# Performance work log

Measured on AMD Instinct MI355X. Metric: run time of the kernel, lower is better.

## Reference

```python
import jax
import jax.numpy as jnp
from jax import lax

D_MODEL = 2048
BATCH = 2
SEQ = 4096
DEPTH = 4

GRID_W = 64
CTX_LEN = 256
N_MIXERS = 3
NORM_EPS = 1e-6

RW_HEAD = 64
RW_HEADS = D_MODEL // RW_HEAD
RW_DECAY_LORA = 96
RW_AAA_LORA = 96
RW_MV_LORA = 64
RW_GATE_LORA = 256
RW_GN_EPS = 64e-5

ATT_HEAD = 128
ATT_HEADS = D_MODEL // ATT_HEAD
GQA_KV_HEADS = 4
GQA_GROUP = ATT_HEADS // GQA_KV_HEADS
KV_DIM = GQA_KV_HEADS * ATT_HEAD
ROPE_THETA = 10000.0
Q_BLOCK = 128
NA_WIN_R = 8
NA_WIN_C = 16

D_FF = ((8 * D_MODEL // 3 + 255) // 256) * 256
CONV_W = 3


def rms_norm(x, g):
    xf = x.astype(jnp.float32)
    y = xf * lax.rsqrt(jnp.mean(xf * xf, axis=-1, keepdims=True) + NORM_EPS)
    return (y * g.astype(jnp.float32)).astype(x.dtype)


def modulate(h, shift, scale):
    return h * (1 + scale) + shift


def centred_shift(h):
    hp = jnp.pad(h, ((0, 0), (1, 1), (0, 0)))
    return 0.5 * (hp[:, :-2] + hp[:, 2:]) - h


def dwconv_seq(u, w, b):
    t = u.shape[1]
    p = CONV_W // 2
    up = jnp.pad(u, ((0, 0), (p, p), (0, 0)))
    y = b
    for j in range(CONV_W):
        y = y + up[:, j:j + t] * w[j]
    return y


def conv_ffn(h, w_up, conv_w, conv_b, w_down):
    u = dwconv_seq(h @ w_up, conv_w, conv_b)
    gate, val = jnp.split(u, 2, axis=-1)
    return (jax.nn.silu(gate) * val) @ w_down


def axial_rope(n_tok):
    t = jnp.arange(n_tok, dtype=jnp.int32)
    pos = jnp.stack([t // GRID_W, t % GRID_W], axis=-1).astype(jnp.float32)
    n_freq = ATT_HEAD // 4
    inv = ROPE_THETA ** (-jnp.arange(n_freq, dtype=jnp.float32) / n_freq)
    ang = pos[:, :, None] * inv
    return jnp.cos(ang), jnp.sin(ang)


def apply_rope(x, cos, sin):
    xf = x.astype(jnp.float32).reshape(x.shape[:-1] + (2, 2, ATT_HEAD // 4))
    x1, x2 = xf[..., 0, :], xf[..., 1, :]
    cs, sn = cos[None, :, None], sin[None, :, None]
    out = jnp.stack([x1 * cs - x2 * sn, x1 * sn + x2 * cs], axis=-2)
    return out.reshape(x.shape).astype(x.dtype)


def attend(q, k, v):
    s = jnp.einsum('bqhgd,bkhd->bhgqk', q, k, preferred_element_type=jnp.float32) * (ATT_HEAD ** -0.5)
    p = jax.nn.softmax(s, axis=-1).astype(v.dtype)
    return jnp.einsum('bhgqk,bkhd->bqhgd', p, v)


def gqa_mixer(hc, hl, w_qkv, q_g, k_g, w_o, cos, sin, need_ctx):
    b, n_lat, _ = hl.shape

    def proj(h):
        t = h.shape[1]
        q, k, v = jnp.split(h @ w_qkv, [D_MODEL, D_MODEL + KV_DIM], axis=-1)
        q = rms_norm(q.reshape(b, t, ATT_HEADS, ATT_HEAD), q_g)
        k = rms_norm(k.reshape(b, t, GQA_KV_HEADS, ATT_HEAD), k_g)
        return q, k, v.reshape(b, t, GQA_KV_HEADS, ATT_HEAD)

    ql, kl, vl = proj(hl)
    qc, kc, vc = proj(hc)
    ql = apply_rope(ql, cos, sin)
    kl = apply_rope(kl, cos, sin)
    keys = jnp.concatenate([kl, kc], axis=1)
    vals = jnp.concatenate([vl, vc], axis=1)
    nb = n_lat // Q_BLOCK
    qb = ql.reshape(b, nb, Q_BLOCK, GQA_KV_HEADS, GQA_GROUP, ATT_HEAD).swapaxes(0, 1)
    ob = lax.map(lambda qblk: attend(qblk, keys, vals), qb)
    out_l = ob.swapaxes(0, 1).reshape(b, n_lat, D_MODEL) @ w_o
    out_c = None
    if need_ctx:
        tc = hc.shape[1]
        oc = attend(qc.reshape(b, tc, GQA_KV_HEADS, GQA_GROUP, ATT_HEAD), kc, vc)
        out_c = oc.reshape(b, tc, D_MODEL) @ w_o
    return out_l, out_c


def na_mixer(hc, hl, w_qkv, q_g, k_g, rpb, w_o, need_ctx):
    b, n_lat, _ = hl.shape
    rows = n_lat // GRID_W
    kr = min(NA_WIN_R, rows)
    n_win = kr * NA_WIN_C
    scale = ATT_HEAD ** -0.5

    def proj(h):
        t = h.shape[1]
        q, k, v = jnp.split(h @ w_qkv, 3, axis=-1)
        shp = (b, t, ATT_HEADS, ATT_HEAD)
        return rms_norm(q.reshape(shp), q_g), rms_norm(k.reshape(shp), k_g), v.reshape(shp)

    ql, kl, vl = proj(hl)
    qc, kc, vc = proj(hc)
    grid = (b, rows, GRID_W, ATT_HEADS, ATT_HEAD)
    kg, vg = kl.reshape(grid), vl.reshape(grid)
    cols = jnp.arange(GRID_W)
    col_idx = jnp.clip(cols - NA_WIN_C // 2, 0, GRID_W - NA_WIN_C)[:, None] + jnp.arange(NA_WIN_C)
    rpb_c = rpb[:, :, col_idx - cols[:, None] + NA_WIN_C - 1]

    def row_block(args):
        r, q_r = args
        rs = jnp.clip(r - kr // 2, 0, rows - kr)
        k_win = lax.dynamic_slice_in_dim(kg, rs, kr, axis=1)[:, :, col_idx]
        v_win = lax.dynamic_slice_in_dim(vg, rs, kr, axis=1)[:, :, col_idx]
        bias = rpb_c[:, rs + jnp.arange(kr) - r + NA_WIN_R - 1]
        s_win = (jnp.einsum('bqhd,brqkhd->bhqrk', q_r, k_win, preferred_element_type=jnp.float32) * scale
                 + bias.transpose(0, 2, 1, 3)[None].astype(jnp.float32))
        s_ctx = jnp.einsum('bqhd,bkhd->bhqk', q_r, kc, preferred_element_type=jnp.float32) * scale
        p = jax.nn.softmax(jnp.concatenate([s_win.reshape(b, ATT_HEADS, GRID_W, n_win), s_ctx], axis=-1),
                           axis=-1).astype(v_win.dtype)
        return (jnp.einsum('bhqrk,brqkhd->bqhd', p[..., :n_win].reshape(s_win.shape), v_win)
                + jnp.einsum('bhqk,bkhd->bqhd', p[..., n_win:], vc))

    q_rows = ql.reshape(grid).swapaxes(0, 1)
    o = lax.map(row_block, (jnp.arange(rows), q_rows))
    out_l = o.swapaxes(0, 1).reshape(b, n_lat, D_MODEL) @ w_o
    out_c = None
    if need_ctx:
        tc = hc.shape[1]
        oc = attend(qc.reshape(b, tc, ATT_HEADS, 1, ATT_HEAD), kc, vc)
        out_c = oc.reshape(b, tc, D_MODEL) @ w_o
    return out_l, out_c


def to_heads(t):
    return t.reshape(t.shape[:-1] + (RW_HEADS, RW_HEAD)).astype(jnp.float32)


def dir_lora(z, p1, p2, act):
    return jnp.einsum('zbtl,zld->zbtd', act(jnp.einsum('btd,zdl->zbtl', z, p1)), p2)


def rwkv_stream(h, mu, w_rkv, w0, w1, w2, a0, a1, a2):
    xx = centred_shift(h)
    xm = h[None] + xx[None] * mu[:, None, None, :]
    r, k, v = jnp.einsum('pbtd,pde->pbte', xm[:3], w_rkv)
    wl = (w0[:, None, None] + dir_lora(xm[3], w1, w2, jnp.tanh)).astype(jnp.float32)
    decay = jnp.exp(-jnp.exp(-jax.nn.softplus(-wl) - 0.5))
    a = jax.nn.sigmoid((a0[:, None, None] + dir_lora(xm[4], a1, a2, lambda t: t)).astype(jnp.float32))
    return r, k, v, xm[2], xm[5], to_heads(decay), to_heads(a)


def wkv_scan(r, w, kk, a, k, v, s0, reverse, emit):
    def step(s, inp):
        r_t, w_t, kk_t, a_t, k_t, v_t = inp
        s_kk = jnp.einsum('bhvk,bhk->bhv', s, kk_t)
        s = (s * w_t[:, :, None, :] - s_kk[..., None] * (kk_t * a_t)[:, :, None, :]
             + v_t[..., None] * k_t[:, :, None, :])
        y = jnp.einsum('bhvk,bhk->bhv', s, r_t) if emit else None
        return s, y
    xs = tuple(jnp.moveaxis(t, 1, 0) for t in (r, w, kk, a, k, v))
    s_fin, ys = lax.scan(step, s0, xs, reverse=reverse)
    return s_fin, (jnp.moveaxis(ys, 0, 1) if emit else None)


def rwkv_time_mix(hc, hl, v_first, mu, w_rkv, w0, w1, w2, a0, a1, a2, g1, g2, k_k, k_a, r_k,
                  ln_g, ln_b, w_o, vres, need_ctx):
    feats = []
    firsts = []
    for n, h in enumerate((hc, hl)):
        r, k, v, xv, xg, decay, a = rwkv_stream(h, mu, w_rkv, w0, w1, w2, a0, a1, a2)
        if vres is None:
            firsts.append(v)
        else:
            v0, v1, v2 = vres
            v = v + (v_first[n] - v) * jax.nn.sigmoid(v0 + (xv @ v1) @ v2)
        kk = to_heads(k * k_k)
        kk = kk * lax.rsqrt(jnp.maximum(jnp.sum(kk * kk, axis=-1, keepdims=True), 1e-24))
        kd = to_heads(k)[None] * (1 + (a - 1) * to_heads(k_a))
        feats.append((to_heads(r), kk, to_heads(v), decay, a, kd, xg))
    if vres is None:
        v_first = (firsts[0], firsts[1])
    (rc, kkc, vc, dc, ac, kdc, xgc), (rl, kkl, vl, dl, al, kdl, xgl) = feats
    b = hl.shape[0]
    y_c = 0.0
    y_l = 0.0
    for d, rev in enumerate((False, True)):
        s0 = jnp.zeros((b, RW_HEADS, RW_HEAD, RW_HEAD), jnp.float32)
        s_c, yc_d = wkv_scan(rc, dc[d], kkc, ac[d], kdc[d], vc, s0, rev, need_ctx)
        _, yl_d = wkv_scan(rl, dl[d], kkl, al[d], kdl[d], vl, s_c, rev, True)
        y_l = y_l + yl_d
        if need_ctx:
            y_c = y_c + yc_d

    def readout(h, y, r, kd, v, xg):
        mean = jnp.mean(y, axis=-1, keepdims=True)
        var = jnp.mean(jnp.square(y - mean), axis=-1, keepdims=True)
        yn = (y - mean) * lax.rsqrt(var + RW_GN_EPS)
        bonus = jnp.sum(jnp.sum(r[None] * kd * r_k.astype(jnp.float32), axis=-1, keepdims=True), axis=0) * v
        o = (yn.reshape(h.shape) * ln_g + ln_b + bonus.reshape(h.shape)).astype(h.dtype)
        g = jax.nn.sigmoid(xg @ g1) @ g2
        return (o * g) @ w_o

    out_l = readout(hl, y_l, rl, kdl, vl, xgl)
    out_c = readout(hc, y_c, rc, kdc, vc, xgc) if need_ctx else None
    return out_l, out_c, v_first


def setup_inputs(seed: int = 0) -> dict:
    key = jax.random.key(seed)
    keys = jax.random.split(key, 48)
    ctr = [0]

    def nk():
        ctr[0] += 1
        return keys[ctr[0] - 1]

    def nrm(shape, std=1.0):
        return std * jax.random.normal(nk(), shape, jnp.float32)

    def uni(shape, lo, hi):
        return jax.random.uniform(nk(), shape, jnp.float32, lo, hi)

    d = D_MODEL
    f = D_FF
    n_a = len(range(0, DEPTH, N_MIXERS))
    n_b = len(range(1, DEPTH, N_MIXERS))
    n_c = len(range(2, DEPTH, N_MIXERS))
    n_vr = max(n_a - 1, 0)
    return {
        'x': nrm((BATCH, SEQ, d)),
        'c': nrm((BATCH, d)),
        'ctx': nrm((BATCH, CTX_LEN, d)),
        'c_ctx': nrm((d,)),
        'mod_w': nrm((DEPTH, d, 6 * d), d ** -0.5),
        'mod_b': nrm((DEPTH, 6 * d), 0.02),
        'norm1_g': 1.0 + nrm((DEPTH, d), 0.02),
        'norm2_g': 1.0 + nrm((DEPTH, d), 0.02),
        'ffn_up': nrm((DEPTH, d, 2 * f), d ** -0.5),
# ... rest of the reference not shown
```

## Files before the change

### kernel.hip

```cpp
#include <hip/hip_runtime.h>
#include <cstdio>
#include <cstdint>

#ifndef MK_ONE_LAUNCH
#define MK_ONE_LAUNCH 1
#endif

constexpr int D = 2048, NB = 2, SEQ = 4096, CTXL = 256, DEPTH = 4;
constexpr int SB = SEQ + CTXL;
constexpr int M = NB * SB;
constexpr int NMB = M / 256;
constexpr int DFF = 5632, DFF2 = 11264;
constexpr int HD = 128, NH = 16, KVH = 4, KVD = 512;
constexpr int RNH = 32;
constexpr float NORM_EPS = 1e-6f, GN_EPS = 64e-5f;

#define GAS __attribute__((address_space(1)))
#define LAS __attribute__((address_space(3)))
typedef unsigned short bf16;
typedef unsigned v4u __attribute__((ext_vector_type(4)));
typedef unsigned v2u __attribute__((ext_vector_type(2)));
typedef float f32x4 __attribute__((ext_vector_type(4)));
typedef float f32x2 __attribute__((ext_vector_type(2)));
typedef short bf16x8 __attribute__((ext_vector_type(8)));

__device__ __forceinline__ int ltid() { int t = threadIdx.x; asm volatile("" : "+v"(t)); return t; }
__device__ __forceinline__ float bflo(unsigned u) { return __uint_as_float(u << 16); }
__device__ __forceinline__ float bfhi(unsigned u) { return __uint_as_float(u & 0xffff0000u); }
__device__ __forceinline__ unsigned cvt_pk_bf16(float lo, float hi) { unsigned r; asm volatile("v_cvt_pk_bf16_f32 %0, %1, %2" : "=v"(r) : "v"(lo), "v"(hi)); return r; }
typedef __bf16 bf16x2_t __attribute__((ext_vector_type(2)));
__device__ __forceinline__ unsigned cvt_pk_bf16_v(float lo, float hi) { const f32x2 v = {lo, hi}; return __builtin_bit_cast(unsigned, __builtin_convertvector(v, bf16x2_t)); }
__device__ __forceinline__ float sigmoidf_(float x) { return 1.0f / (1.0f + __expf(-x)); }
__device__ __forceinline__ float wave_sum(float v) {
#pragma unroll
    for (int o = 1; o < 64; o <<= 1) v += __shfl_xor(v, o);
    return v;
}
template <int CTRL> __device__ __forceinline__ float dppmov(float v) { return __builtin_bit_cast(float, __builtin_amdgcn_update_dpp(0, __builtin_bit_cast(int, v), CTRL, 0xF, 0xF, true)); }
__device__ __forceinline__ float sum16(float v) {
    v += dppmov<0xB1>(v); v += dppmov<0x4E>(v); v += dppmov<0x141>(v); v += dppmov<0x140>(v); return v;
}

constexpr size_t MiB = 1u << 20;
constexpr size_t WS_CTL = 0, CTL_ZERO_BYTES = 1 * MiB;
constexpr size_t WS_MOD = 1 * MiB;
constexpr size_t WS_X = 2 * MiB;
constexpr size_t WS_H = 70 * MiB;
constexpr size_t WS_O = 104 * MiB;
constexpr size_t WS_V0 = 138 * MiB;
constexpr size_t WS_UPT = 172 * MiB;
constexpr size_t WS_DNT = 348 * MiB;
constexpr size_t WS_RWT = 436 * MiB;
constexpr size_t WS_RL2T = 492 * MiB;
constexpr size_t WS_RWOT = 504 * MiB;
constexpr size_t WS_NAQKVT = 520 * MiB;
constexpr size_t WS_NAOT = 544 * MiB;
constexpr size_t WS_GAQKVT = 552 * MiB;
constexpr size_t WS_GAOT = 564 * MiB;
constexpr size_t WS_S0 = 572 * MiB;
constexpr size_t WS_RKV = WS_S0;
constexpr size_t WS_L1O = WS_S0 + 102 * MiB;
constexpr size_t WS_DEC = WS_S0 + 119 * MiB;
constexpr size_t WS_AA = WS_S0 + 255 * MiB;
constexpr size_t WS_GG = WS_S0 + 323 * MiB;
constexpr size_t WS_VG = WS_S0 + 357 * MiB;
constexpr size_t WS_PART = WS_S0 + 391 * MiB;
constexpr size_t WS_Y = WS_S0 + 435 * MiB;
constexpr size_t WS_XM = WS_S0 + 571 * MiB;
constexpr size_t WS_OPS = WS_S0 + 571 * MiB;
constexpr size_t WS_BON = WS_S0 + 435 * MiB + 72 * MiB;
constexpr size_t WS_H32 = WS_DEC;
constexpr size_t WS_QKV = WS_S0;
constexpr size_t WS_ACT = WS_S0 + 188 * MiB;
constexpr size_t WS_HALO = WS_S0 + 282 * MiB;
constexpr size_t WS_END = WS_S0 + 945 * MiB;
constexpr size_t SZ_ACT = (size_t)M * D * 2;

namespace pg8 {
#define PG8_LAS __attribute__((address_space(3)))
typedef unsigned short bf16_t;
typedef unsigned u32x4 __attribute__((ext_vector_type(4)));
constexpr int BM = 256, BK = 64, HALF = 128, HTB = HALF * BK * 2, STAGE_BYTES = 8 * HTB, NXCD = 8, WGM = 4;

__host__ __device__ __forceinline__ int lds_byte(int r, int c) { const int st = (r >> 4) * 2 + (c >> 5), rr = r & 15, cc = c & 31, ob = rr * 64 + cc * 2; return st * 1024 + (ob ^ (((ob >> 9) & 1) << 5)); }
__host__ __device__ __forceinline__ void stage_rc(int b, int& R, int& C) { const int st = b / 1024, sb = b % 1024, swz = sb ^ (((sb >> 9) & 1) << 5); R = (st >> 1) * 16 + swz / 64; C = (st & 1) * 32 + (swz % 64) / 2; }
__host__ __device__ __forceinline__ int perm32(int rho) { const int n = rho >> 4, i = rho & 15; return 8 * (i >> 2) + 4 * n + (i & 3); }

struct Unit { int pm, pn, lm, ln, sub, kofs, nt, kpart; };
struct Gemm { const bf16_t* A; const bf16_t* Bt; int K; };

struct SubP { int nN, pmBase, pnBase, cum; };
struct OrdTab { int nsub, total, pad0, pad1; SubP sp[8]; };

struct MultiOrder {
    const OrdTab* T; int nM, G, c, lat_only, nt;
    __device__ __forceinline__ bool next(int i, Unit& u) const {
        const int total = lat_only ? T->total / 34 * 32 : T->total;
        const long L = (long)i * G + c; if (L >= total) return false;
        int w = (int)L; { const int q = total / NXCD, r = total % NXCD, xcd = w % NXCD, off = w / NXCD; w = (xcd < r ? xcd * (q + 1) : r * (q + 1) + (xcd - r) * q) + off; }
        int s = 0; const int ns = T->nsub; const int nMe = lat_only ? 32 : nM;
        if (lat_only) { while (s + 1 < ns && w >= T->sp[s + 1].cum / 34 * 32) ++s; }
        else { while (s + 1 < ns && w >= T->sp[s + 1].cum) ++s; }
        const int lw = w - (lat_only ? T->sp[s].cum / 34 * 32 : T->sp[s].cum), nN = T->sp[s].nN;
        const int nig = WGM * nN, gid = lw / nig, fm = gid * WGM, gsz = (nMe - fm) < WGM ? (nMe - fm) : WGM;
        int lm = fm + ((lw % nig) % gsz); const int ln = (lw % nig) / gsz;
        if (lat_only) lm += (lm >= 16) ? 1 : 0;
        u.lm = lm; u.ln = ln; u.sub = s; u.pm = T->sp[s].pmBase + lm; u.pn = T->sp[s].pnBase + ln; u.kofs = 0; u.nt = nt; u.kpart = -1;
        if (T->pad0) { if (s < 2) { u.kofs = (ln >> 3) * 128; u.nt = 2; } else if (s == 3) u.nt = 2; }
        return true;
    }
};
struct SplitCtxOrder {
    int G, c, ntFull, KS, ntPart, with_ctx;
    __device__ __forceinline__ bool next(int i, Unit& u) const {
        const long L = (long)i * G + c; const int nfull = 256, total = nfull + (with_ctx ? 16 * KS : 0);
// ... 103 lines not shown
        E(acc, cur, wr, wc, fr, fq);
        if (!has_next) break;
#pragma unroll
        for (int a = 0; a < 2; ++a)
#pragma unroll
            for (int b = 0; b < 2; ++b)
#pragma unroll
                for (int m = 0; m < 4; ++m)
#pragma unroll
                    for (int n = 0; n < 2; ++n) acc[a][b][m][n] = (f32x4){0.f, 0.f, 0.f, 0.f};
        cur = nxt; cA = nA; cB = nB; ++ui;
        if constexpr (ALIGN_EPI) { if (wr == 1) PG8_BAR; }
    }
    PG8_WAIT_V(0);
    if constexpr (!ALIGN_EPI) { if (wr == 0) PG8_BAR; }
    PG8_BAR;
#undef PG8_SA
#undef PG8_SB
#undef PG8_STAGE
#undef PG8_LDA
#undef PG8_LDB
#undef PG8_MMA
#undef PG8_WAIT_V
#undef PG8_WAIT_L
#undef PG8_BAR
#undef PG8_SCHED
}
}

enum { ORD_RW0 = 0, ORD_RW1, ORD_L20, ORD_L21, ORD_N8, ORD_N24, ORD_N12, ORD_N44, ORD_N };
#define SUBS1(n) {1, 34 * (n), 0, 0, {{(n), 0, 0, 0}, {0,0,0,0},{0,0,0,0},{0,0,0,0},{0,0,0,0},{0,0,0,0},{0,0,0,0},{0,0,0,0}}}
__constant__ pg8::OrdTab g_ord[ORD_N] = {
    {6, 34 * 27, 0, 0, {{8, 0, 0, 0}, {8, 34, 8, 34 * 8}, {8, 68, 16, 34 * 16}, {1, 102, 24, 34 * 24}, {1, 136, 25, 34 * 25}, {1, 170, 26, 34 * 26}, {0,0,0,0}, {0,0,0,0}}},
    {7, 34 * 28, 0, 0, {{8, 0, 0, 0}, {8, 34, 8, 34 * 8}, {8, 68, 16, 34 * 16}, {1, 102, 24, 34 * 24}, {1, 136, 25, 34 * 25}, {1, 170, 26, 34 * 26}, {1, 68, 27, 34 * 27}, {0,0,0,0}}},
    {3, 34 * 40, 1, 0, {{16, 0, 0, 0}, {16, 34, 16, 34 * 16}, {8, 68, 32, 34 * 32}, {0,0,0,0},{0,0,0,0},{0,0,0,0},{0,0,0,0},{0,0,0,0}}},
    {4, 34 * 48, 1, 0, {{16, 0, 0, 0}, {16, 34, 16, 34 * 16}, {8, 68, 32, 34 * 32}, {8, 102, 40, 34 * 40}, {0,0,0,0},{0,0,0,0},{0,0,0,0},{0,0,0,0}}},
    SUBS1(8), SUBS1(24), SUBS1(12), SUBS1(44)
};
struct OutDesc { unsigned long long off; int ldc, mode, nsplit; unsigned long long split_stride; int bias_in, bias_off; };
enum { OD_RW0 = 0, OD_RW1, OD_L20, OD_L21, OD_NAQKV, OD_GAQKV, OD_UP, OD_N };
#define ODZ {0, 0, 0, 1, 0, -1, 0}
__constant__ OutDesc g_od[OD_N][8] = {
    { {WS_RKV, 2048, 0, 1 << 20, 0, -1, 0}, {WS_RKV + SZ_ACT, 2048, 0, 1 << 20, 0, -1, 0}, {WS_V0, 2048, 0, 1 << 20, 0, -1, 0},
      {WS_L1O, 256, 1, 1 << 20, 0, -1, 0}, {WS_L1O + (size_t)M * 512, 256, 0, 1 << 20, 0, -1, 0}, {WS_L1O + (size_t)M * 1024, 256, 2, 1 << 20, 0, -1, 0}, ODZ, ODZ },
    { {WS_RKV, 2048, 0, 1 << 20, 0, -1, 0}, {WS_RKV + SZ_ACT, 2048, 0, 1 << 20, 0, -1, 0}, {WS_RKV + 2 * SZ_ACT, 2048, 0, 1 << 20, 0, -1, 0},
      {WS_L1O, 256, 1, 1 << 20, 0, -1, 0}, {WS_L1O + (size_t)M * 512, 256, 0, 1 << 20, 0, -1, 0}, {WS_L1O + (size_t)M * 1024, 256, 2, 1 << 20, 0, -1, 0},
      {WS_L1O + (size_t)M * 1536, 256, 0, 1 << 20, 0, -1, 0}, ODZ },
    { {WS_DEC, 2048, 4, 8, (unsigned long long)M * 2048, 14, 0}, {WS_AA, 2048, 3, 8, (unsigned long long)M * 2048, 17, 0}, {WS_GG, 2048, 0, 1 << 20, 0, -1, 0}, ODZ, ODZ, ODZ, ODZ, ODZ },
    { {WS_DEC, 2048, 4, 8, (unsigned long long)M * 2048, 14, 4096}, {WS_AA, 2048, 3, 8, (unsigned long long)M * 2048, 17, 4096}, {WS_GG, 2048, 0, 1 << 20, 0, -1, 0},
      {WS_VG, 2048, 3, 1 << 20, 0, 28, 0}, ODZ, ODZ, ODZ, ODZ },
    { {WS_QKV, 6144, 0, 1 << 20, 0, -1, 0}, ODZ, ODZ, ODZ, ODZ, ODZ, ODZ, ODZ },
    { {WS_QKV, 3072, 0, 1 << 20, 0, -1, 0}, ODZ, ODZ, ODZ, ODZ, ODZ, ODZ, ODZ },
    { {WS_QKV, 11264, 0, 1 << 20, 0, -1, 0}, ODZ, ODZ, ODZ, ODZ, ODZ, ODZ, ODZ },
};

struct Args { const float* in[40]; float* out; unsigned char* ws; int ph_lo, ph_hi; };

struct EpiGen {
    static constexpr bool PERM = true;
    unsigned char* ws; const OutDesc* od; const float* const* in;
    __device__ __forceinline__ void operator()(const f32x4 (&acc)[2][2][4][2], const pg8::Unit& u, int wr, int wc, int fr, int fq) const {
        const OutDesc* d = od + u.sub;
        const int ldc = d->ldc, mode = d->mode, nsplit = d->nsplit;
        const int sp = u.ln / nsplit, lnl = u.ln - sp * nsplit;
        const int row0 = u.lm * 256 + wr * 64 + fr, col0 = lnl * 256 + wc * 32 + 8 * fq, bcol0 = u.ln * 256 + wc * 32 + 8 * fq;
        unsigned char* base = ws + d->off;
        const size_t esplit = (size_t)sp * d->split_stride;
        const float* bias = (d->bias_in >= 0) ? (in[d->bias_in] + d->bias_off) : nullptr;
        f32x4 bv[2][2];
#pragma unroll
        for (int bj = 0; bj < 2; ++bj)
#pragma unroll
            for (int n = 0; n < 2; ++n) bv[bj][n] = bias ? *(const f32x4*)(bias + bcol0 + bj * 128 + 4 * n) : (f32x4){0.f, 0.f, 0.f, 0.f};
#pragma unroll
        for (int ai = 0; ai < 2; ++ai)
#pragma unroll
            for (int m = 0; m < 4; ++m) {
                const size_t eoff = esplit + (size_t)(row0 + ai * 128 + m * 16) * ldc + col0;
#pragma unroll
                for (int bj = 0; bj < 2; ++bj) {
                    f32x4 v0 = acc[ai][bj][m][0] + bv[bj][0], v1 = acc[ai][bj][m][1] + bv[bj][1];
                    if (mode == 1) {
#pragma unroll
                        for (int j = 0; j < 4; ++j) { v0[j] = 1.f - 2.f / (1.f + __expf(2.f * v0[j])); v1[j] = 1.f - 2.f / (1.f + __expf(2.f * v1[j])); }
                    } else if (mode == 2 || mode == 3) {
#pragma unroll
                        for (int j = 0; j < 4; ++j) { v0[j] = sigmoidf_(v0[j]); v1[j] = sigmoidf_(v1[j]); }
                    } else if (mode == 4) {
#pragma unroll
                        for (int j = 0; j < 4; ++j) { v0[j] = __expf(-0.6065306597f * sigmoidf_(v0[j])); v1[j] = __expf(-0.6065306597f * sigmoidf_(v1[j])); }
                    }
                    if (mode == 4) {
                        typedef _Float16 h2 __attribute__((ext_vector_type(2)));
                        pg8::u32x4 w;
                        w.x = __builtin_bit_cast(unsigned, (h2){(_Float16)(1.f - v0[0]), (_Float16)(1.f - v0[1])}); w.y = __builtin_bit_cast(unsigned, (h2){(_Float16)(1.f - v0[2]), (_Float16)(1.f - v0[3])});
                        w.z = __builtin_bit_cast(unsigned, (h2){(_Float16)(1.f - v1[0]), (_Float16)(1.f - v1[1])}); w.w = __builtin_bit_cast(unsigned, (h2){(_Float16)(1.f - v1[2]), (_Float16)(1.f - v1[3])});
                        *(pg8::u32x4*)((bf16*)base + eoff + bj * 128) = w;
                    } else {
                        pg8::u32x4 w; w.x = cvt_pk_bf16(v0[0], v0[1]); w.y = cvt_pk_bf16(v0[2], v0[3]); w.z = cvt_pk_bf16(v1[0], v1[1]); w.w = cvt_pk_bf16(v1[2], v1[3]);
                        *(pg8::u32x4*)((bf16*)base + eoff + bj * 128) = w;
                    }
                }
            }
    }
};
struct EpiRes {
    static constexpr bool PERM = true;
    bf16* X; const float* gate3; float* outp; float* part; const float* xin;
    __device__ __forceinline__ void operator()(const f32x4 (&acc)[2][2][4][2], const pg8::Unit& u, int wr, int wc, int fr, int fq) const {
        const int b = u.lm / 17, tb = u.lm - b * 17; const int isctx = (tb == 16);
        const float* gate = gate3 + (size_t)(isctx ? 2 : b) * (6 * D);
        const int row0 = u.lm * 256 + wr * 64 + fr, col0 = u.ln * 256 + wc * 32 + 8 * fq;
        if (u.kpart >= 0) {
            float* pb = part + ((size_t)u.kpart * 512 + (size_t)b * 256 + wr * 64 + fr) * D + col0;
#pragma unroll
            for (int ai = 0; ai < 2; ++ai)
#pragma unroll
                for (int m = 0; m < 4; ++m)
#pragma unroll
                    for (int bj = 0; bj < 2; ++bj) { float* p = pb + (size_t)(ai * 128 + m * 16) * D + bj * 128; *(f32x4*)p = acc[ai][bj][m][0]; *(f32x4*)(p + 4) = acc[ai][bj][m][1]; }
            return;
        }
        if (outp && isctx) return;
        const long radj = (long)(b * 16 + tb) * 256 - (long)u.lm * 256;
        f32x4 gv[2][2];
#pragma unroll
        for (int bj = 0; bj < 2; ++bj)
#pragma unroll
            for (int n = 0; n < 2; ++n) gv[bj][n] = *(const f32x4*)(gate + col0 + bj * 128 + 4 * n);
#pragma unroll
        for (int ai = 0; ai < 2; ++ai)
#pragma unroll
            for (int m = 0; m < 4; ++m) {
                const int row = row0 + ai * 128 + m * 16;
                bf16* xb = X + (size_t)row * D + col0;
#pragma unroll
                for (int bj = 0; bj < 2; ++bj) {
                    f32x4 x0, x1;
                    if (xin) { const float* xp = xin + (size_t)(row + radj) * D + col0 + bj * 128; x0 = *(const f32x4*)xp; x1 = *(const f32x4*)(xp + 4); }
                    else { const pg8::u32x4 t = *(const pg8::u32x4*)(xb + bj * 128); x0 = (f32x4){bflo(t.x), bfhi(t.x), bflo(t.y), bfhi(t.y)}; x1 = (f32x4){bflo(t.z), bfhi(t.z), bflo(t.w), bfhi(t.w)}; }
                    const f32x4 y0 = x0 + gv[bj][0] * acc[ai][bj][m][0], y1 = x1 + gv[bj][1] * acc[ai][bj][m][1];
                    if (outp) { float* op = outp + (size_t)(row + radj) * D + col0 + bj * 128; *(f32x4*)op = y0; *(f32x4*)(op + 4) = y1; }
                    else { pg8::u32x4 w; w.x = cvt_pk_bf16(y0.x, y0.y); w.y = cvt_pk_bf16(y0.z, y0.w); w.z = cvt_pk_bf16(y1.x, y1.y); w.w = cvt_pk_bf16(y1.z, y1.w); *(pg8::u32x4*)(xb + bj * 128) = w; }
                }
            }
    }
};


struct EpiQKV {
    static constexpr bool PERM = true;
    bf16* O; int ldc, nqk, nq; const float* qg; const float* kg; int rope; LAS float* part;
    __device__ __forceinline__ void operator()(const f32x4 (&acc)[2][2][4][2], const pg8::Unit& u, int wr, int wc, int fr_in, int fq_in) const {
        int fr = fr_in, fq = fq_in; asm volatile("" : "+v"(fr), "+v"(fq));
        const bool isqk = u.ln < nqk;
        if (isqk) {
#pragma unroll
            for (int ai = 0; ai < 2; ++ai)
#pragma unroll
                for (int m = 0; m < 4; ++m)
#pragma unroll
                    for (int bj = 0; bj < 2; ++bj) {
                        const f32x4 a = acc[ai][bj][m][0], b = acc[ai][bj][m][1];
                        float s = ((a.x * a.x + a.y * a.y) + (a.z * a.z + a.w * a.w)) + ((b.x * b.x + b.y * b.y) + (b.z * b.z + b.w * b.w));
                        { const auto x = __builtin_amdgcn_permlane16_swap(__float_as_uint(s), __float_as_uint(s), false, false); s = __uint_as_float(x[0]) + __uint_as_float(x[1]); }
                        { const auto x = __builtin_amdgcn_permlane32_swap(__float_as_uint(s), __float_as_uint(s), false, false); s = __uint_as_float(x[0]) + __uint_as_float(x[1]); }
                        if (fq == 0) part[((ai * 128 + wr * 64 + m * 16 + fr) * 2 + bj) * 4 + wc] = s;
// ... 439 lines not shown
    {13, 3ull * 2048 * 2048, 2048, 2048, WS_RWT + 28ull * 256 * 2048 * 2, 0}, {13, 4ull * 2048 * 2048, 2048, 2048, WS_RWT + 28ull * 256 * 2048 * 2, 2048}, {13, 5ull * 2048 * 2048, 2048, 2048, WS_RWT + 28ull * 256 * 2048 * 2, 4096},
    {27, 0, 2048, 2048, WS_RWOT, 0}, {27, 1ull * 2048 * 2048, 2048, 2048, WS_RWOT + 2048ull * 2048 * 2, 0},
    {31, 0, 2048, 6144, WS_NAQKVT, 0}, {35, 0, 2048, 2048, WS_NAOT, 0}, {36, 0, 2048, 3072, WS_GAQKVT, -2}, {39, 0, 2048, 2048, WS_GAOT, 0},
};
__device__ __forceinline__ void pro_transposes(Frame& F) {
    LAS float* scr = (LAS float*)(F.lds + RING_OFF + F.wave * 16384);
    int base = 0;
    for (int jb = 0; jb < NTJ; ++jb) {
        const int K = g_tj[jb].K, N = g_tj[jb].N, nkb = K / 64, nnb = N / 32, nit = nkb * nnb;
        const float* W = F.in[g_tj[jb].in_idx] + g_tj[jb].in_off; bf16* WT = (bf16*)(F.ws + g_tj[jb].dst_off); const int ro = g_tj[jb].row_off;
        int first = (F.gw - base % F.NGW + F.NGW) % F.NGW;
        for (int it = first; it < nit; it += F.NGW) {
            const int nb = it % nnb; int roff = ro;
            if (ro < 0) { const int n0 = 32 * nb, nn = n0 < DFF ? n0 : n0 - DFF; roff = ((nn >> 7) * 256 + (n0 < DFF ? 0 : 128) + (nn & 127)) - n0; }
            int rstr = 1;
            if (ro == -2) { const int n0 = 32 * nb; roff = 0; if (n0 < 2560) { roff = ((n0 >> 6) * 64 + ((n0 >> 5) & 1)) - n0; rstr = 2; } }
            transpose_item(W, N, WT, K, roff, scr, it / nnb, nb, F.lane, rstr);
        }
        base += nit;
    }
}
__device__ __forceinline__ void pro_small(Frame& F) {
    const size_t gt = (size_t)F.vcu * 512 + F.tid, NT = (size_t)F.G * 512;
    for (int j = 0; j < 2; ++j) {
        bf16* RWT = (bf16*)(F.ws + WS_RWT) + (size_t)j * 28 * 256 * 2048;
        for (size_t i = gt; i < (size_t)1024 * 2048; i += NT) {
            const int rr = (int)(i / 2048), k = (int)(i % 2048), blk = rr >> 8, n = rr & 255; float v = 0.f;
            if (blk == 0) { const int d = n >> 7, q = n & 127; if (q < 96) v = F.in[15][(((size_t)j * 2 + d) * 2048 + k) * 96 + q]; }
            else if (blk == 1) { const int d = n >> 7, q = n & 127; if (q < 96) v = F.in[18][(((size_t)j * 2 + d) * 2048 + k) * 96 + q]; }
            else if (blk == 2) { v = F.in[20][((size_t)j * 2048 + k) * 256 + n]; }
            else { if (j == 1 && n < 64) v = F.in[29][(size_t)k * 64 + n]; }
            RWT[(size_t)(6144 + rr) * 2048 + k] = (bf16)(cvt_pk_bf16(v, 0.f) & 0xffffu);
        }
        bf16* L2T = (bf16*)(F.ws + WS_RL2T) + (size_t)j * 48 * 256 * 256;
        for (size_t i = gt; i < (size_t)12288 * 256; i += NT) {
            const int rr = (int)(i / 256), k = (int)(i % 256); float v = 0.f;
            if (rr < 4096) { const int d = rr / 2048, c = rr % 2048; const int kk = k - d * 128; if (kk >= 0 && kk < 96) v = F.in[16][(((size_t)j * 2 + d) * 96 + kk) * 2048 + c]; }
            else if (rr < 8192) { const int r2 = rr - 4096, d = r2 / 2048, c = r2 % 2048; const int kk = k - d * 128; if (kk >= 0 && kk < 96) v = F.in[19][(((size_t)j * 2 + d) * 96 + kk) * 2048 + c]; }
            else if (rr < 10240) { const int c = rr - 8192; v = F.in[21][((size_t)j * 256 + k) * 2048 + c]; }
            else { const int c = rr - 10240; if (j == 1 && k < 64) v = F.in[30][(size_t)k * 2048 + c]; }
            L2T[i] = (bf16)(cvt_pk_bf16(v, 0.f) & 0xffffu);
        }
    }
}
__device__ __forceinline__ void pro_mod(Frame& F) {
    LAS float* sl = (LAS float*)(F.lds + RING_OFF);
    LAS float* red = (LAS float*)(F.lds + RING_OFF + 32768);
    for (int i = F.tid; i < 3 * 2048; i += 512) { const int s = i / 2048, d = i % 2048; const float c = (s < 2) ? F.in[1][s * 2048 + d] : F.in[3][d]; sl[i] = c * sigmoidf_(c); }
    __syncthreads();
    float* MOD = (float*)(F.ws + WS_MOD);
    for (int it = F.vcu; it < 256; it += F.G) {
        const int l = it >> 6, blk = it & 63, col = 192 * blk + 3 * F.lane;
        const float* W = F.in[4] + (size_t)l * 2048 * 12288 + col;
        float a[3][3];
#pragma unroll
        for (int s = 0; s < 3; ++s) { a[s][0] = 0.f; a[s][1] = 0.f; a[s][2] = 0.f; }
        const int d0 = F.wave * 256;
#pragma unroll 8
        for (int dd = 0; dd < 256; ++dd) {
            const int d = d0 + dd; const float* wp = W + (size_t)d * 12288;
            const float w0 = __builtin_nontemporal_load(wp), w1 = __builtin_nontemporal_load(wp + 1), w2 = __builtin_nontemporal_load(wp + 2);
#pragma unroll
            for (int s = 0; s < 3; ++s) { const float sv = sl[s * 2048 + d]; a[s][0] += sv * w0; a[s][1] += sv * w1; a[s][2] += sv * w2; }
        }
#pragma unroll
        for (int s = 0; s < 3; ++s)
#pragma unroll
            for (int e = 0; e < 3; ++e) red[(F.wave * 9 + s * 3 + e) * 64 + F.lane] = a[s][e];
        __syncthreads();
        for (int idx = F.tid; idx < 576; idx += 512) {
            const int s = idx / 192, cc = idx % 192, ln = cc / 3, e = cc % 3; float v = 0.f;
#pragma unroll
            for (int w = 0; w < 8; ++w) v += red[(w * 9 + s * 3 + e) * 64 + ln];
            const int j = 192 * blk + cc;
            MOD[((size_t)l * 3 + s) * 12288 + j] = v + F.in[5][(size_t)l * 12288 + j];
        }
        __syncthreads();
    }
}

__device__ __forceinline__ void phase_norm(Frame& F, const float* gain, const float* mod3  , bf16* Hout, float* H32, int nparts, const float* pgate  , int lat_only,
                                           const float* xin_lat = nullptr, const float* xin_ctx = nullptr  ) {
    bf16* X = (bf16*)(F.ws + WS_X); const float* PART = (const float*)(F.ws + WS_PART);
    for (int row = F.gw; row < M; row += F.NGW) {
        int pos, len; const int s = row_seqinfo(row, pos, len);
        if (lat_only && s == 2) continue;
        v2u* xr = (v2u*)(X + (size_t)row * D) + F.lane;
        const f32x4* xs = nullptr;
        if (s == 2) { if (xin_ctx) xs = (const f32x4*)(xin_ctx + ((size_t)(row / SB) * CTXL + pos) * D) + F.lane; }
        else if (xin_lat) xs = (const f32x4*)(xin_lat + ((size_t)(row / SB) * SEQ + pos) * D) + F.lane;
        f32x4 v[8]; float ss = 0.f;
        if (xs) {
#pragma unroll
            for (int j = 0; j < 8; ++j) v[j] = xs[64 * j];
        } else {
#pragma unroll
            for (int j = 0; j < 8; ++j) { const v2u t_ = xr[64 * j]; v[j] = (f32x4){bflo(t_.x), bfhi(t_.x), bflo(t_.y), bfhi(t_.y)}; }
        }
        if (xs && s == 2 && nparts == 0) {
#pragma unroll
            for (int j = 0; j < 8; ++j) { v2u t_; t_.x = cvt_pk_bf16(v[j].x, v[j].y); t_.y = cvt_pk_bf16(v[j].z, v[j].w); xr[64 * j] = t_; }
        }
        if (nparts > 0 && s == 2) {
            const int crow = (row / SB) * 256 + pos;
            f32x4 a[8];
#pragma unroll
            for (int j = 0; j < 8; ++j) a[j] = (f32x4){0.f, 0.f, 0.f, 0.f};
            for (int k = 0; k < nparts; ++k) { const f32x4* pp = (const f32x4*)(PART + ((size_t)k * 512 + crow) * D) + F.lane;
#pragma unroll
                for (int j = 0; j < 8; ++j) a[j] += pp[64 * j]; }
#pragma unroll
            for (int j = 0; j < 8; ++j) { v[j] += a[j] * *(const f32x4*)(pgate + 4 * F.lane + 256 * j); v2u t_; t_.x = cvt_pk_bf16(v[j].x, v[j].y); t_.y = cvt_pk_bf16(v[j].z, v[j].w); xr[64 * j] = t_; }
        }
#pragma unroll
        for (int j = 0; j < 8; ++j) ss += (v[j].x * v[j].x + v[j].y * v[j].y) + (v[j].z * v[j].z + v[j].w * v[j].w);
        const float rstd = rsqrtf(wave_sum(ss) * (1.f / D) + NORM_EPS);
        const float* sh = mod3 + (size_t)s * (6 * D); const float* sc = sh + D;
#pragma unroll
        for (int j = 0; j < 8; ++j) {
            const int col = 4 * F.lane + 256 * j;
            const f32x4 g = *(const f32x4*)(gain + col), a = *(const f32x4*)(sc + col), b = *(const f32x4*)(sh + col);
            f32x4 y = v[j] * rstd * g; y = y * (a + 1.0f) + b;
            v2u o; o.x = cvt_pk_bf16(y.x, y.y); o.y = cvt_pk_bf16(y.z, y.w);
            *(v2u*)(Hout + (size_t)row * D + col) = o;
            if (H32) *(f32x4*)(H32 + (size_t)row * D + col) = y;
        }
    }
}
__device__ __forceinline__ void phase_xm(Frame& F, const float* mu  ) {
    const bf16* Hb = (const bf16*)(F.ws + WS_H); bf16* XM = (bf16*)(F.ws + WS_XM);
    for (int row = F.gw; row < M; row += F.NGW) {
        int pos, len; (void)row_seqinfo(row, pos, len);
        const bool hp = pos > 0, hn = pos + 1 < len;
#pragma unroll
        for (int j = 0; j < 8; ++j) {
            const int col = 4 * F.lane + 256 * j;
            const v2u z2 = {0u, 0u};
            const v2u hr = *(const v2u*)(Hb + (size_t)row * D + col);
            const v2u ar = hp ? *(const v2u*)(Hb + (size_t)(row - 1) * D + col) : z2, br = hn ? *(const v2u*)(Hb + (size_t)(row + 1) * D + col) : z2;
            const f32x4 h = {bflo(hr.x), bfhi(hr.x), bflo(hr.y), bfhi(hr.y)}, a = {bflo(ar.x), bfhi(ar.x), bflo(ar.y), bfhi(ar.y)}, b = {bflo(br.x), bfhi(br.x), bflo(br.y), bfhi(br.y)};
            const f32x4 xx = (a + b) * 0.5f - h;
#pragma unroll
            for (int p = 0; p < 6; ++p) {
                const f32x4 m = *(const f32x4*)(mu + p * D + col); const f32x4 y = h + xx * m;
                v2u o; o.x = cvt_pk_bf16(y.x, y.y); o.y = cvt_pk_bf16(y.z, y.w);
                *(v2u*)(XM + ((size_t)p * M + row) * D + col) = o;
            }
        }
    }
}
constexpr int SCH = 16, NCHUNK = SB / SCH;
__device__ __forceinline__ int rho0(int hi, int i) { return (i & 3) + 4 * hi + 8 * (i >> 2); }
__device__ __forceinline__ int chunk_row0(int b, int d, int c) { const int sg = 16 * c; if (sg < CTXL) return b * SB + SEQ + (d ? CTXL - 1 - sg : sg); const int t = sg - CTXL; return b * SB + (d ? SEQ - 1 - t : t); }
__device__ __forceinline__ float sum64(float v) {
    v = sum16(v);
    { const auto x = __builtin_amdgcn_permlane16_swap(__float_as_uint(v), __float_as_uint(v), false, false); v = __uint_as_float(x[0]) + __uint_as_float(x[1]); }
    { const auto x = __builtin_amdgcn_permlane32_swap(__float_as_uint(v), __float_as_uint(v), false, false); v = __uint_as_float(x[0]) + __uint_as_float(x[1]); }
    return v;
}
__device__ __forceinline__ bf16x8 pack8(float a0, float a1, float a2, float a3, float a4, float a5, float a6, float a7) {
    v4u w; w.x = cvt_pk_bf16_v(a0, a1); w.y = cvt_pk_bf16_v(a2, a3); w.z = cvt_pk_bf16_v(a4, a5); w.w = cvt_pk_bf16_v(a6, a7); return __builtin_bit_cast(bf16x8, w);
}
typedef float f32x16 __attribute__((ext_vector_type(16)));
__device__ __forceinline__ bf16x8 mk8(unsigned a, unsigned b, unsigned c, unsigned d) { return __builtin_bit_cast(bf16x8, (v4u){a, b, c, d}); }
__device__ __forceinline__ constexpr int brev4(int s) { return ((s & 1) << 3) | ((s & 2) << 1) | ((s & 4) >> 1) | ((s & 8) >> 3); }
__device__ __forceinline__ float red16x64(const float (&x)[16], int lane) {
    const bool b3 = lane & 8, b2 = lane & 4, b1 = lane & 2, b0 = lane & 1;
    float y[8], z[4], w[2];
#pragma unroll
    for (int i = 0; i < 8; ++i) { const float keep = b3 ? x[2 * i + 1] : x[2 * i], send = b3 ? x[2 * i] : x[2 * i + 1]; y[i] = keep + dppmov<0x140>(send); }
#pragma unroll
    for (int i = 0; i < 4; ++i) { const float keep = b2 ? y[2 * i + 1] : y[2 * i], send = b2 ? y[2 * i] : y[2 * i + 1]; z[i] = keep + dppmov<0x141>(send); }
#pragma unroll
    for (int i = 0; i < 2; ++i) { const float keep = b1 ? z[2 * i + 1] : z[2 * i], send = b1 ? z[2 * i] : z[2 * i + 1]; w[i] = keep + dppmov<0x4E>(send); }
    float v; { const float keep = b0 ? w[1] : w[0], send = b0 ? w[0] : w[1]; v = keep + dppmov<0xB1>(send); }
    { const auto t = __builtin_amdgcn_permlane16_swap(__float_as_uint(v), __float_as_uint(v), false, false); v = __uint_as_float(t[0]) + __uint_as_float(t[1]); }
    { const auto t = __builtin_amdgcn_permlane32_swap(__float_as_uint(v), __float_as_uint(v), false, false); v = __uint_as_float(t[0]) + __uint_as_float(t[1]); }
    return v;
}
constexpr size_t WS_RS = WS_OPS;
constexpr size_t WS_VF = WS_OPS + 2 * MiB;
__device__ __forceinline__ void phase_rs(Frame& F, int j) {
    const bf16* Kt = (const bf16*)(F.ws + WS_RKV + SZ_ACT); const float* k_k = F.in[22] + (size_t)j * D; float* RS = (float*)(F.ws + WS_RS);
    const int lane = F.lane;
    f32x4 kg[8];
#pragma unroll
    for (int i = 0; i < 8; ++i) kg[i] = *(const f32x4*)(k_k + 32 * lane + 4 * i);
    for (int row = F.gw; row < M; row += F.NGW) {
        const v4u* kr = (const v4u*)(Kt + (size_t)row * D + 32 * lane);
        float acc = 0.f;
#pragma unroll
        for (int i = 0; i < 4; ++i) { const v4u t = kr[i];
            const float x0 = bflo(t.x) * kg[2 * i][0], x1 = bfhi(t.x) * kg[2 * i][1], x2 = bflo(t.y) * kg[2 * i][2], x3 = bfhi(t.y) * kg[2 * i][3];
            const float x4 = bflo(t.z) * kg[2 * i + 1][0], x5 = bfhi(t.z) * kg[2 * i + 1][1], x6 = bflo(t.w) * kg[2 * i + 1][2], x7 = bfhi(t.w) * kg[2 * i + 1][3];
            acc += x0 * x0 + x1 * x1 + x2 * x2 + x3 * x3 + x4 * x4 + x5 * x5 + x6 * x6 + x7 * x7; }
        acc += dppmov<0xB1>(acc);
        if (!(lane & 1)) RS[(size_t)row * 32 + (lane >> 1)] = __builtin_amdgcn_rsqf(fmaxf(acc, 1e-24f));
    }
}
constexpr int FS_NS = 8, FS_SLOT = 11776, FS_A4 = 4352, FS_AW = 8448, FS_A23 = 9472, FS_GAM = 10496, FS_V = 10752;
constexpr int FS_SCR = FS_NS * FS_SLOT, FS_SCRSZ = 5440, FS_FLAGS = FS_SCR + 6 * FS_SCRSZ;
static_assert(FS_FLAGS + 64 <= RING_BYTES, "fused scan LDS");
__device__ __forceinline__ bf16x8 fs_frag(const LAS unsigned char* base, int mb, int jj, int m, int g) {
    const v2u lo = *(const LAS v2u*)(base + mb * 2176 + (8 * jj + g) * 136 + m * 8), hh = *(const LAS v2u*)(base + mb * 2176 + (8 * jj + 4 + g) * 136 + m * 8);
    return __builtin_bit_cast(bf16x8, (v4u){lo.x, lo.y, hh.x, hh.y});
}
__device__ __forceinline__ void phase_scanfused(Frame& F, int j, const bf16* Vsrc) {
    const bf16* R = (const bf16*)(F.ws + WS_RKV); const bf16* Kt = (const bf16*)(F.ws + WS_RKV + SZ_ACT);
    const unsigned short* DEC = (const unsigned short*)(F.ws + WS_DEC); const bf16* AA = (const bf16*)(F.ws + WS_AA);
    const float* k_k = F.in[22] + (size_t)j * D; const float* k_a = F.in[23] + (size_t)j * D; const float* r_k = F.in[24] + (size_t)j * D;
// ... 411 lines not shown
```

Before: 5.326 ms.

## Split context-row norm across whole workgroup and use fast reciprocal in activations

Latent rows stay one per wave in the norm phase. Context rows are now handled one per workgroup, with each of the 8 waves covering a 256-column slice. The split-K partial sums (up to 11 parts) are loaded in parallel and the row sum of squares is reduced through LDS, so the heavy context rows, which serialize the partial-sum reads, no longer sit on a single wave. Sigmoid and tanh epilogues also switch to the hardware rcp approximation instead of a full divide. The change adds a barrier per context row and a fixed cap of 11 partial sums, and the rcp approximation carries a small precision cost.

```diff
diff --git a/kernel.hip b/kernel.hip
--- a/kernel.hip
+++ b/kernel.hip
@@ -30,7 +30,7 @@
 __device__ __forceinline__ unsigned cvt_pk_bf16(float lo, float hi) { unsigned r; asm volatile("v_cvt_pk_bf16_f32 %0, %1, %2" : "=v"(r) : "v"(lo), "v"(hi)); return r; }
 typedef __bf16 bf16x2_t __attribute__((ext_vector_type(2)));
 __device__ __forceinline__ unsigned cvt_pk_bf16_v(float lo, float hi) { const f32x2 v = {lo, hi}; return __builtin_bit_cast(unsigned, __builtin_convertvector(v, bf16x2_t)); }
-__device__ __forceinline__ float sigmoidf_(float x) { return 1.0f / (1.0f + __expf(-x)); }
+__device__ __forceinline__ float sigmoidf_(float x) { return __builtin_amdgcn_rcpf(1.0f + __expf(-x)); }
 __device__ __forceinline__ float wave_sum(float v) {
 #pragma unroll
     for (int o = 1; o < 64; o <<= 1) v += __shfl_xor(v, o);
@@ -300,7 +300,7 @@
                     f32x4 v0 = acc[ai][bj][m][0] + bv[bj][0], v1 = acc[ai][bj][m][1] + bv[bj][1];
                     if (mode == 1) {
 #pragma unroll
-                        for (int j = 0; j < 4; ++j) { v0[j] = 1.f - 2.f / (1.f + __expf(2.f * v0[j])); v1[j] = 1.f - 2.f / (1.f + __expf(2.f * v1[j])); }
+                        for (int j = 0; j < 4; ++j) { v0[j] = 1.f - 2.f * __builtin_amdgcn_rcpf(1.f + __expf(2.f * v0[j])); v1[j] = 1.f - 2.f * __builtin_amdgcn_rcpf(1.f + __expf(2.f * v1[j])); }
                     } else if (mode == 2 || mode == 3) {
 #pragma unroll
                         for (int j = 0; j < 4; ++j) { v0[j] = sigmoidf_(v0[j]); v1[j] = sigmoidf_(v1[j]); }
@@ -906,35 +906,16 @@
 __device__ __forceinline__ void phase_norm(Frame& F, const float* gain, const float* mod3  , bf16* Hout, float* H32, int nparts, const float* pgate  , int lat_only,
                                            const float* xin_lat = nullptr, const float* xin_ctx = nullptr  ) {
     bf16* X = (bf16*)(F.ws + WS_X); const float* PART = (const float*)(F.ws + WS_PART);
-    for (int row = F.gw; row < M; row += F.NGW) {
-        int pos, len; const int s = row_seqinfo(row, pos, len);
-        if (lat_only && s == 2) continue;
+    for (int li = F.gw; li < NB * SEQ; li += F.NGW) {
+        const int s = li / SEQ, pos = li - s * SEQ, row = s * SB + pos;
         v2u* xr = (v2u*)(X + (size_t)row * D) + F.lane;
-        const f32x4* xs = nullptr;
-        if (s == 2) { if (xin_ctx) xs = (const f32x4*)(xin_ctx + ((size_t)(row / SB) * CTXL + pos) * D) + F.lane; }
-        else if (xin_lat) xs = (const f32x4*)(xin_lat + ((size_t)(row / SB) * SEQ + pos) * D) + F.lane;
         f32x4 v[8]; float ss = 0.f;
-        if (xs) {
+        if (xin_lat) { const f32x4* xs = (const f32x4*)(xin_lat + ((size_t)s * SEQ + pos) * D) + F.lane;
 #pragma unroll
             for (int j = 0; j < 8; ++j) v[j] = xs[64 * j];
         } else {
 #pragma unroll
             for (int j = 0; j < 8; ++j) { const v2u t_ = xr[64 * j]; v[j] = (f32x4){bflo(t_.x), bfhi(t_.x), bflo(t_.y), bfhi(t_.y)}; }
-        }
-        if (xs && s == 2 && nparts == 0) {
-#pragma unroll
-            for (int j = 0; j < 8; ++j) { v2u t_; t_.x = cvt_pk_bf16(v[j].x, v[j].y); t_.y = cvt_pk_bf16(v[j].z, v[j].w); xr[64 * j] = t_; }
-        }
-        if (nparts > 0 && s == 2) {
-            const int crow = (row / SB) * 256 + pos;
-            f32x4 a[8];
-#pragma unroll
-            for (int j = 0; j < 8; ++j) a[j] = (f32x4){0.f, 0.f, 0.f, 0.f};
-            for (int k = 0; k < nparts; ++k) { const f32x4* pp = (const f32x4*)(PART + ((size_t)k * 512 + crow) * D) + F.lane;
-#pragma unroll
-                for (int j = 0; j < 8; ++j) a[j] += pp[64 * j]; }
-#pragma unroll
-            for (int j = 0; j < 8; ++j) { v[j] += a[j] * *(const f32x4*)(pgate + 4 * F.lane + 256 * j); v2u t_; t_.x = cvt_pk_bf16(v[j].x, v[j].y); t_.y = cvt_pk_bf16(v[j].z, v[j].w); xr[64 * j] = t_; }
         }
 #pragma unroll
         for (int j = 0; j < 8; ++j) ss += (v[j].x * v[j].x + v[j].y * v[j].y) + (v[j].z * v[j].z + v[j].w * v[j].w);
@@ -950,6 +931,40 @@
             if (H32) *(f32x4*)(H32 + (size_t)row * D + col) = y;
         }
     }
+    if (lat_only) return;
+    LAS float* red = (LAS float*)(F.lds + RING_OFF);
+    int par = 0;
+    for (int ci = F.vcu; ci < NB * CTXL; ci += F.G, par ^= 1) {
+        const int bb = ci / CTXL, pos = ci - bb * CTXL, row = bb * SB + SEQ + pos, col = 256 * F.wave + 4 * F.lane;
+        v2u* xr = (v2u*)(X + (size_t)row * D + col);
+        f32x4 v;
+        if (xin_ctx) v = *(const f32x4*)(xin_ctx + ((size_t)bb * CTXL + pos) * D + col);
+        else { const v2u t_ = *xr; v = (f32x4){bflo(t_.x), bfhi(t_.x), bflo(t_.y), bfhi(t_.y)}; }
+        if (nparts > 0) {
+            f32x4 pv[11];
+#pragma unroll
+            for (int k = 0; k < 11; ++k) pv[k] = (k < nparts) ? *(const f32x4*)(PART + ((size_t)k * 512 + ci) * D + col) : (f32x4){0.f, 0.f, 0.f, 0.f};
+            f32x4 a = pv[0];
+#pragma unroll
+            for (int k = 1; k < 11; ++k) a += pv[k];
+            v += a * *(const f32x4*)(pgate + col);
+        }
+        if (nparts > 0 || xin_ctx) { v2u t_; t_.x = cvt_pk_bf16(v.x, v.y); t_.y = cvt_pk_bf16(v.z, v.w); *xr = t_; }
+        const float ssw = wave_sum((v.x * v.x + v.y * v.y) + (v.z * v.z + v.w * v.w));
+        if (F.lane == 0) red[par * 8 + F.wave] = ssw;
+        __syncthreads();
+        float ss = 0.f;
+#pragma unroll
+        for (int w = 0; w < 8; ++w) ss += red[par * 8 + w];
+        const float rstd = rsqrtf(ss * (1.f / D) + NORM_EPS);
+        const float* sh = mod3 + (size_t)2 * (6 * D); const float* sc = sh + D;
+        const f32x4 g = *(const f32x4*)(gain + col), a_ = *(const f32x4*)(sc + col), b_ = *(const f32x4*)(sh + col);
+        f32x4 y = v * rstd * g; y = y * (a_ + 1.0f) + b_;
+        v2u o; o.x = cvt_pk_bf16(y.x, y.y); o.y = cvt_pk_bf16(y.z, y.w);
+        *(v2u*)(Hout + (size_t)row * D + col) = o;
+        if (H32) *(f32x4*)(H32 + (size_t)row * D + col) = y;
+    }
+    __syncthreads();
 }
 __device__ __forceinline__ void phase_xm(Frame& F, const float* mu  ) {
     const bf16* Hb = (const bf16*)(F.ws + WS_H); bf16* XM = (bf16*)(F.ws + WS_XM);
```

Result: faster. 5.154 ms (-3.2%).
